# Performance work log

Measured on AMD Instinct MI355X. Metric: run time of the kernel, lower is better.

Reference implementation:

```python
"""Hybrid conditioned decoder trunk: DEPTH layers of (parallel-head-group token mixing + PEER channel mixing).

Inputs:
  x               (BATCH, SEQ, D_MODEL)  residual stream
  c               (BATCH, D_MODEL)       per-sequence conditioning vector
  rel_bias        (N_BUCKETS, N_Q_HEADS) T5 relative-position bias table, shared by all layers
  per-layer parameters stacked on a leading DEPTH axis (see setup_inputs)
Output:
  (BATCH, SEQ, D_MODEL)

Each layer:
  h   = RMSNorm(x) * (1 + scale1) + shift1                       (adaLN from c)
  P   = h @ W_in, columns split into head groups of three mixers:
        A: short gated conv      y = B * conv3(C * h_c)
        B: sliding-window GQA (window 128) + QK-norm + T5 bias + per-head sinks
        C: chunked spatial gating y = u * (tril(W_s) LN(v) + b) inside 128-position chunks
  x   = x + gate1 * (concat_g RMSNorm_g(y_g) @ W_out)
  h2  = RMSNorm(x) * (1 + scale2) + shift2
  x   = x + gate2 * PEER(h2)   (product-key retrieval over 128^2 single-neuron experts)
"""
import math
import jax, jax.numpy as jnp
from jax import lax
import numpy as np

D_MODEL = 1024
BATCH = 8
SEQ = 4096
DEPTH = 4

D_MIX = D_MODEL
HEAD_DIM = 64
N_Q_HEADS = 8
N_KV_HEADS = 2
GQA_GROUP = N_Q_HEADS // N_KV_HEADS
D_ATTN = N_Q_HEADS * HEAD_DIM
D_KV = N_KV_HEADS * HEAD_DIM
WINDOW = 128
ATT_BLOCK = 128
N_BUCKETS = 32
MAX_DISTANCE = 128
D_CONV = D_MIX // 4
CONV_WIDTH = 3
D_SGU = D_MIX // 4
SGU_GROUPS = 4
SGU_GROUP_DIM = D_SGU // SGU_GROUPS
SGU_CHUNK = 128
IN_SPLITS = (D_ATTN, D_KV, D_KV, D_CONV, D_CONV, D_CONV, D_SGU, D_SGU)
D_IN = D_ATTN + 2 * D_KV + 3 * D_CONV + 2 * D_SGU
PEER_HEADS = 8
PEER_TOPK = 16
N_KEYS = 128
N_EXPERTS = N_KEYS * N_KEYS
PEER_QDIM = 256
PEER_HALF = PEER_QDIM // 2
PEER_TOKEN_BLOCK = 128
EPS = 1e-6
NEG_INF = -1e30


def rms_norm(x, g):
    xf = x.astype(jnp.float32)
    y = xf * lax.rsqrt(jnp.mean(xf * xf, axis=-1, keepdims=True) + EPS)
    return (y * g.astype(jnp.float32)).astype(x.dtype)


def t5_causal_bucket(dist):
    max_exact = N_BUCKETS // 2
    d = jnp.maximum(dist, 0)
    log_ratio = jnp.log(jnp.maximum(d, 1).astype(jnp.float32) / max_exact) / math.log(MAX_DISTANCE / max_exact)
    large = max_exact + (log_ratio * (N_BUCKETS - max_exact)).astype(jnp.int32)
    large = jnp.minimum(large, N_BUCKETS - 1)
    return jnp.where(d < max_exact, d, large)


def sliding_window_attention(q, k, v, sink, rel_bias):
    B, S = q.shape[0], q.shape[1]
    nb = S // ATT_BLOCK
    qb = q.reshape(B, nb, ATT_BLOCK, N_KV_HEADS, GQA_GROUP, HEAD_DIM)
    kb = k.reshape(B, nb, ATT_BLOCK, N_KV_HEADS, HEAD_DIM)
    vb = v.reshape(B, nb, ATT_BLOCK, N_KV_HEADS, HEAD_DIM)

    def with_prev(t):
        prev = jnp.pad(t[:, :-1], ((0, 0), (1, 0), (0, 0), (0, 0), (0, 0)))
        return jnp.concatenate([prev, t], axis=2)

    kw, vw = with_prev(kb), with_prev(vb)
    logits = jnp.einsum('bnqkgd,bnskd->bnkgqs', qb, kw,
                        preferred_element_type=jnp.float32) * (HEAD_DIM ** -0.5)
    q_idx = jnp.arange(ATT_BLOCK)[:, None]
    s_idx = jnp.arange(2 * ATT_BLOCK)[None, :]
    dist = q_idx + ATT_BLOCK - s_idx
    in_window = (dist >= 0) & (dist < WINDOW)
    blk = jnp.arange(nb)[:, None, None]
    key_exists = (blk * ATT_BLOCK + s_idx[None] - ATT_BLOCK) >= 0
    mask = in_window[None] & key_exists
    bias = rel_bias.astype(jnp.float32)[t5_causal_bucket(dist)]
    bias = bias.transpose(2, 0, 1).reshape(N_KV_HEADS, GQA_GROUP, ATT_BLOCK, 2 * ATT_BLOCK)
    logits = jnp.where(mask[None, :, None, None], logits + bias, NEG_INF)
    sink_l = sink.astype(jnp.float32).reshape(1, 1, N_KV_HEADS, GQA_GROUP, 1, 1)
    m = jnp.maximum(jnp.max(logits, axis=-1, keepdims=True), sink_l)
    p = jnp.exp(logits - m)
    p = p / (jnp.sum(p, axis=-1, keepdims=True) + jnp.exp(sink_l - m))
    out = jnp.einsum('bnkgqs,bnskd->bnqkgd', p.astype(v.dtype), vw)
    return out.reshape(B, S, D_ATTN)


def short_conv_mixer(b_gate, c_gate, h, conv_w):
    S = h.shape[1]
    z = c_gate * h
    zp = jnp.pad(z, ((0, 0), (CONV_WIDTH - 1, 0), (0, 0)))
    conv = zp[:, 0:S] * conv_w[0]
    for j in range(1, CONV_WIDTH):
        conv = conv + zp[:, j:j + S] * conv_w[j]
    return b_gate * conv


def chunked_spatial_gating(u, v, w_s, b_s):
    B, S = u.shape[0], u.shape[1]
    nc = S // SGU_CHUNK
    vf = v.astype(jnp.float32).reshape(B, S, SGU_GROUPS, SGU_GROUP_DIM)
    mu = jnp.mean(vf, axis=-1, keepdims=True)
    var = jnp.mean(jnp.square(vf - mu), axis=-1, keepdims=True)
    vn = ((vf - mu) * lax.rsqrt(var + EPS)).astype(v.dtype)
    vn = vn.reshape(B, nc, SGU_CHUNK, SGU_GROUPS, SGU_GROUP_DIM)
    causal = jnp.tril(jnp.ones((SGU_CHUNK, SGU_CHUNK), dtype=w_s.dtype))
    w = w_s * causal[None]
    mixed = jnp.einsum('gts,bnsgc->bntgc', w, vn) + b_s.T[None, None, :, :, None]
    return u * mixed.reshape(B, S, D_SGU)


def peer_ffn(h, w_pq, sub_keys, expert_down, expert_up):
    B, S, D = h.shape
    tokens = h.reshape(-1, PEER_TOKEN_BLOCK, D)

    def block(t):
        T = t.shape[0]
        q = (t @ w_pq).reshape(T, PEER_HEADS, 2, PEER_HALF)
        s = jnp.einsum('thpk,hpnk->thpn', q, sub_keys, preferred_element_type=jnp.float32)
        top_s, top_i = lax.top_k(s, PEER_TOPK)
        cand_s = top_s[:, :, 0, :, None] + top_s[:, :, 1, None, :]
        cand_i = top_i[:, :, 0, :, None] * N_KEYS + top_i[:, :, 1, None, :]
        best_s, best_pos = lax.top_k(cand_s.reshape(T, PEER_HEADS, PEER_TOPK * PEER_TOPK), PEER_TOPK)
        experts = jnp.take_along_axis(cand_i.reshape(T, PEER_HEADS, PEER_TOPK * PEER_TOPK), best_pos, axis=-1)
        gate = jax.nn.softmax(best_s, axis=-1)
        u = expert_down[experts]
        act = jax.nn.gelu(jnp.einsum('td,thkd->thk', t, u, preferred_element_type=jnp.float32),
                          approximate=False)
        wgt = (gate * act).astype(t.dtype)
        vv = expert_up[experts]
        return jnp.einsum('thk,thkd->td', wgt, vv)

    return lax.map(block, tokens).reshape(B, S, D)


def hybrid_layer(x, c_act, rel_bias, w_ada, b_ada, norm1_g, norm2_g, w_in, q_norm_g, k_norm_g,
                 attn_sink, conv_w, sgu_w, sgu_b, out_norm_g, w_out, peer_wq, peer_sub_keys,
                 peer_down, peer_up):
    B, S = x.shape[0], x.shape[1]
    mod = (c_act @ w_ada + b_ada)[:, None, :]
    sh1, sc1, g1, sh2, sc2, g2 = jnp.split(mod, 6, axis=-1)
    h = rms_norm(x, norm1_g) * (1 + sc1) + sh1
    proj = h @ w_in
    split_pts = [int(i) for i in np.cumsum(IN_SPLITS)[:-1]]
    q, k, v, cb, cc, ch, su, sv = jnp.split(proj, split_pts, axis=-1)
    q = rms_norm(q.reshape(B, S, N_Q_HEADS, HEAD_DIM), q_norm_g)
    k = rms_norm(k.reshape(B, S, N_KV_HEADS, HEAD_DIM), k_norm_g)
    v = v.reshape(B, S, N_KV_HEADS, HEAD_DIM)
    y_attn = sliding_window_attention(q, k, v, attn_sink, rel_bias)
    y_conv = short_conv_mixer(cb, cc, ch, conv_w)
    y_sgu = chunked_spatial_gating(su, sv, sgu_w, sgu_b)
    ga, gc, gs = jnp.split(out_norm_g, [D_ATTN, D_ATTN + D_CONV])
    merged = jnp.concatenate([rms_norm(y_attn, ga), rms_norm(y_conv, gc), rms_norm(y_sgu, gs)], axis=-1)
    x = x + g1 * (merged @ w_out)
    h2 = rms_norm(x, norm2_g) * (1 + sc2) + sh2
    x = x + g2 * peer_ffn(h2, peer_wq, peer_sub_keys, peer_down, peer_up)
    return x


def setup_inputs(seed: int = 0) -> dict:
    key = jax.random.key(seed)
    ks = jax.random.split(key, 20)
    f32 = jnp.float32
    nrm = lambda k, shape, s: jax.random.normal(k, shape, f32) * s
    return {
        "x": nrm(ks[0], (BATCH, SEQ, D_MODEL), 1.0),
        "c": nrm(ks[1], (BATCH, D_MODEL), 1.0),
        "rel_bias": nrm(ks[2], (N_BUCKETS, N_Q_HEADS), 0.5),
        "w_ada": nrm(ks[3], (DEPTH, D_MODEL, 6 * D_MODEL), 0.5 * D_MODEL ** -0.5),
        "b_ada": nrm(ks[4], (DEPTH, 6 * D_MODEL), 0.02),
        "norm1_g": 1.0 + nrm(ks[5], (DEPTH, D_MODEL), 0.02),
        "norm2_g": 1.0 + nrm(ks[6], (DEPTH, D_MODEL), 0.02),
        "w_in": nrm(ks[7], (DEPTH, D_MODEL, D_IN), D_MODEL ** -0.5),
        "q_norm_g": 1.0 + nrm(ks[8], (DEPTH, HEAD_DIM), 0.02),
        "k_norm_g": 1.0 + nrm(ks[9], (DEPTH, HEAD_DIM), 0.02),
        "attn_sink": nrm(ks[10], (DEPTH, N_Q_HEADS), 0.5),
        "conv_w": nrm(ks[11], (DEPTH, CONV_WIDTH, D_CONV), CONV_WIDTH ** -0.5),
        "sgu_w": nrm(ks[12], (DEPTH, SGU_GROUPS, SGU_CHUNK, SGU_CHUNK), SGU_CHUNK ** -0.5),
        "sgu_b": 1.0 + nrm(ks[13], (DEPTH, SGU_GROUPS, SGU_CHUNK), 0.02),
        "out_norm_g": 1.0 + nrm(ks[14], (DEPTH, D_MIX), 0.02),
        "w_out": nrm(ks[15], (DEPTH, D_MIX, D_MODEL), D_MIX ** -0.5),
        "peer_wq": nrm(ks[16], (DEPTH, D_MODEL, PEER_HEADS * PEER_QDIM), D_MODEL ** -0.5),
        "peer_sub_keys": nrm(ks[17], (DEPTH, PEER_HEADS, 2, N_KEYS, PEER_HALF), PEER_HALF ** -0.5),
        "peer_down": nrm(ks[18], (DEPTH, N_EXPERTS, D_MODEL), D_MODEL ** -0.5),
        "peer_up": nrm(ks[19], (DEPTH, N_EXPERTS, D_MODEL), 0.5 * PEER_HEADS ** -0.5),
    }


def reference(x, c, rel_bias, w_ada, b_ada, norm1_g, norm2_g, w_in, q_norm_g, k_norm_g, attn_sink,
              conv_w, sgu_w, sgu_b, out_norm_g, w_out, peer_wq, peer_sub_keys, peer_down, peer_up):
    c_act = jax.nn.silu(c)
    for l in range(DEPTH):
        x = hybrid_layer(x, c_act, rel_bias, w_ada[l], b_ada[l], norm1_g[l], norm2_g[l], w_in[l],
                         q_norm_g[l], k_norm_g[l], attn_sink[l], conv_w[l], sgu_w[l], sgu_b[l],
                         out_norm_g[l], w_out[l], peer_wq[l], peer_sub_keys[l], peer_down[l], peer_up[l])
    return x
```

## Files before the change

kernel.hip:

```cpp
#include <hip/hip_runtime.h>
#include <cstdio>
#include <cstdint>
#include <hip/hip_cooperative_groups.h>
namespace cg = cooperative_groups;


namespace op {
#define DI __device__ __forceinline__
typedef unsigned short bf16_t;
typedef short bf16x8 __attribute__((ext_vector_type(8)));
typedef float f32x16 __attribute__((ext_vector_type(16)));
typedef float f32x2 __attribute__((ext_vector_type(2)));
typedef unsigned u32x4 __attribute__((ext_vector_type(4)));
typedef unsigned u32x2 __attribute__((ext_vector_type(2)));
typedef __bf16 bf16v2 __attribute__((ext_vector_type(2)));
constexpr int D = 1024, NB = 8, S = 4096, DEPTH = 4, T = NB * S, NTILE = T / 128;
constexpr float EPS = 1e-6f;
constexpr int PL_SEID = 0, PL_SWGT = 32768, PL_END = 98304, PL_RIDX = 98304;
constexpr int LDS_EPI = 32768, LDS_SSQ = 102400, LDS_RSTD1 = 110592, LDS_BIAS = 128 * 1024, LDS_BYTES = 132 * 1024;
constexpr int REP_GEMM = 1, REP_ROUTE = 1, REP_MIX = 1, REP_NORM = 1, REP_P0 = 1;
#define MFMA32(a, b, c) __builtin_amdgcn_mfma_f32_32x32x16_bf16((a), (b), (c), 0, 0, 0)

DI unsigned pk2(float lo, float hi) { f32x2 v = {lo, hi}; return __builtin_bit_cast(unsigned, __builtin_convertvector(v, bf16v2)); }
DI int opaque_v(int x) { asm volatile("" : "+v"(x)); return x; }
DI int opaque_s(int x) { asm volatile("" : "+s"(x)); return x; }
DI int crow(int reg, int hh) { return (reg & 3) + 8 * (reg >> 2) + 4 * hh; }
template <int CTRL> DI float dppf(float v) { return __int_as_float(__builtin_amdgcn_update_dpp(0, __float_as_int(v), CTRL, 0xf, 0xf, true)); }
template <int CTRL> DI int dppi(int v) { return __builtin_amdgcn_update_dpp(0, v, CTRL, 0xf, 0xf, true); }
DI float red16_sum(float v) { v += dppf<0xB1>(v); v += dppf<0x4E>(v); v += dppf<0x141>(v); v += dppf<0x140>(v); return v; }
DI float red16_max(float v) { v = fmaxf(v, dppf<0xB1>(v)); v = fmaxf(v, dppf<0x4E>(v)); v = fmaxf(v, dppf<0x141>(v)); v = fmaxf(v, dppf<0x140>(v)); return v; }
DI float x16_sum(float v) { auto s = __builtin_amdgcn_permlane16_swap(__float_as_uint(v), __float_as_uint(v), false, false); return __uint_as_float(s[0]) + __uint_as_float(s[1]); }
DI float x32_sum(float v) { auto s = __builtin_amdgcn_permlane32_swap(__float_as_uint(v), __float_as_uint(v), false, false); return __uint_as_float(s[0]) + __uint_as_float(s[1]); }
DI float x16_max(float v) { auto s = __builtin_amdgcn_permlane16_swap(__float_as_uint(v), __float_as_uint(v), false, false); return fmaxf(__uint_as_float(s[0]), __uint_as_float(s[1])); }
DI float x32_max(float v) { auto s = __builtin_amdgcn_permlane32_swap(__float_as_uint(v), __float_as_uint(v), false, false); return fmaxf(__uint_as_float(s[0]), __uint_as_float(s[1])); }
DI float red32_sum(float v) { return x16_sum(red16_sum(v)); }
DI float wave_sum(float v) { return x32_sum(x16_sum(red16_sum(v))); }
DI float wave_max(float v) { return x32_max(x16_max(red16_max(v))); }

DI int col_perm(int npos, int mode) {
    if (mode == 1 && npos >= 1024 && npos < 1536) { const int q = npos - 1024, w = q >> 6, nb = (q >> 5) & 1, r = q & 31; return (nb ? 1280 : 1024) + 32 * w + r; }
    return npos;
}
DI void conv_wfrag_item(const float* __restrict__ W, int N, int KB, bf16_t* __restrict__ WF, int gid, int mode) {
    const int l = gid & 63, kb = (gid >> 6) % KB, nbt = (gid >> 6) / KB, r = l & 31, hh = l >> 5;
    const int n = col_perm(nbt * 32 + r, mode);
    const float* p = W + (size_t)(kb * 16 + 8 * hh) * N + n;
    float v[8];
#pragma unroll
    for (int j = 0; j < 8; ++j) v[j] = p[(size_t)j * N];
    u32x4 o; o.x = pk2(v[0], v[1]); o.y = pk2(v[2], v[3]); o.z = pk2(v[4], v[5]); o.w = pk2(v[6], v[7]);
    *(u32x4*)(WF + (size_t)gid * 8) = o;
}

DI void norm_to_frag(const float* __restrict__ x, const float* __restrict__ g, const float* __restrict__ sh, const float* __restrict__ sc, bf16_t* __restrict__ hA, float* rstd_lds, int tile, int tid, bool have_rstd) {
    tid = opaque_v(tid); tile = opaque_s(tile);
    const int w = tid >> 6, lane = tid & 63;
    float cg[16], cs[16], ch[16];
#pragma unroll
    for (int j = 0; j < 2; ++j)
#pragma unroll
        for (int q = 0; q < 2; ++q) {
            const int c = 512 * j + 8 * lane + 4 * q;
            const float4 a = *(const float4*)(g + c), b = *(const float4*)(sc + c), d = *(const float4*)(sh + c);
            cg[8 * j + 4 * q] = a.x * (1.f + b.x); cg[8 * j + 4 * q + 1] = a.y * (1.f + b.y); cg[8 * j + 4 * q + 2] = a.z * (1.f + b.z); cg[8 * j + 4 * q + 3] = a.w * (1.f + b.w);
            ch[8 * j + 4 * q] = d.x; ch[8 * j + 4 * q + 1] = d.y; ch[8 * j + 4 * q + 2] = d.z; ch[8 * j + 4 * q + 3] = d.w;
            cs[8 * j + 4 * q] = 0.f; cs[8 * j + 4 * q + 1] = 0.f; cs[8 * j + 4 * q + 2] = 0.f; cs[8 * j + 4 * q + 3] = 0.f;
        }
    (void)cs;
#pragma unroll 8
    for (int rr = 0; rr < 16; ++rr) {
        const int row = w * 16 + rr;
        const float* xr = x + ((size_t)tile * 128 + row) * D + 8 * lane;
        float v[16];
#pragma unroll
        for (int j = 0; j < 2; ++j)
#pragma unroll
            for (int q = 0; q < 2; ++q) { const float4 a = *(const float4*)(xr + 512 * j + 4 * q); v[8 * j + 4 * q] = a.x; v[8 * j + 4 * q + 1] = a.y; v[8 * j + 4 * q + 2] = a.z; v[8 * j + 4 * q + 3] = a.w; }
        float r;
        if (have_rstd) r = rstd_lds[row];
        else {
            float ss = 0.f;
#pragma unroll
            for (int e = 0; e < 16; ++e) ss += v[e] * v[e];
            r = rsqrtf(wave_sum(ss) * (1.f / D) + EPS);
        }
        bf16_t* orow = hA + ((size_t)tile * 128 + row) * D + 8 * lane;
#pragma unroll
        for (int j = 0; j < 2; ++j) {
            u32x4 o;
            o.x = pk2(v[8 * j] * r * cg[8 * j] + ch[8 * j], v[8 * j + 1] * r * cg[8 * j + 1] + ch[8 * j + 1]);
            o.y = pk2(v[8 * j + 2] * r * cg[8 * j + 2] + ch[8 * j + 2], v[8 * j + 3] * r * cg[8 * j + 3] + ch[8 * j + 3]);
            o.z = pk2(v[8 * j + 4] * r * cg[8 * j + 4] + ch[8 * j + 4], v[8 * j + 5] * r * cg[8 * j + 5] + ch[8 * j + 5]);
            o.w = pk2(v[8 * j + 6] * r * cg[8 * j + 6] + ch[8 * j + 6], v[8 * j + 7] * r * cg[8 * j + 7] + ch[8 * j + 7]);
            *(u32x4*)(orow + 512 * j) = o;
        }
    }
}

template <int ORIENT>
DI void kloop(f32x16 (&acc)[4][2], const bf16_t* __restrict__ At, const bf16_t* __restrict__ W0, const bf16_t* __restrict__ W1, char* lds, int tid, int lane) {
    tid = opaque_v(tid); lane = opaque_v(lane);
#pragma unroll
    for (int mb = 0; mb < 4; ++mb)
#pragma unroll
        for (int nb = 0; nb < 2; ++nb)
#pragma unroll
            for (int i = 0; i < 16; ++i) acc[mb][nb][i] = 0.f;
    {
    const int c8_ = (tid >> 3) & 7, rowA_ = (tid >> 6) * 8 + (tid & 7);
    const u32x4* Ag = (const u32x4*)(At + (unsigned)(rowA_ * 1024 + c8_ * 8));
    const int ldsA_ = ((((c8_ >> 1) * 4 + (rowA_ >> 5)) * 64) + (rowA_ & 31) + 32 * (c8_ & 1)) * 16;
    const u32x4* W0g = (const u32x4*)W0 + lane;
    const u32x4* W1g = (const u32x4*)W1 + lane;
    u32x4 wq[4][2], arA[2], arB[2];
    arA[0] = Ag[0]; arA[1] = Ag[8192]; arB[0] = Ag[8]; arB[1] = Ag[8 + 8192];
#pragma unroll
    for (int kk = 0; kk < 4; ++kk) { wq[kk][0] = W0g[kk * 64]; wq[kk][1] = W1g[kk * 64]; }
    *(u32x4*)(lds + ldsA_) = arA[0]; *(u32x4*)(lds + ldsA_ + 2048) = arA[1];
    __syncthreads();
#define KL_ITER(KC, ARL, ARS) do { \
        char* cur = lds + ((KC) & 1) * 16384; \
        char* nxt = lds + (((KC) + 1) & 1) * 16384; \
        const int kn = (KC) < 15 ? (KC) + 1 : 15, k2 = (KC) < 14 ? (KC) + 2 : 15; \
        if ((KC) < 14) { ARL[0] = Ag[k2 * 8]; ARL[1] = Ag[k2 * 8 + 8192]; } \
        __builtin_amdgcn_sched_barrier(0); \
        _Pragma("unroll") for (int kk = 0; kk < 4; ++kk) { \
            bf16x8 afr[4]; \
            _Pragma("unroll") for (int mb = 0; mb < 4; ++mb) afr[mb] = *(const bf16x8*)(cur + ((kk * 4 + mb) * 64 + lane) * 16); \
            _Pragma("unroll") for (int mb = 0; mb < 4; ++mb) \
                _Pragma("unroll") for (int nb = 0; nb < 2; ++nb) { \
                    const bf16x8 wf = __builtin_bit_cast(bf16x8, wq[kk][nb]); \
                    if (ORIENT == 0) acc[mb][nb] = MFMA32(afr[mb], wf, acc[mb][nb]); \
                    else acc[mb][nb] = MFMA32(wf, afr[mb], acc[mb][nb]); \
                } \
            if ((KC) < 15) { wq[kk][0] = W0g[(kn * 4 + kk) * 64]; wq[kk][1] = W1g[(kn * 4 + kk) * 64]; } \
            __builtin_amdgcn_sched_barrier(0); \
        } \
        if ((KC) < 15) { *(u32x4*)(nxt + ldsA_) = ARS[0]; *(u32x4*)(nxt + ldsA_ + 2048) = ARS[1]; } \
        __syncthreads(); \
    } while (0)
    for (int kc = 0; kc < 16; kc += 2) { KL_ITER(kc, arA, arB); KL_ITER(kc + 1, arB, arA); }
#undef KL_ITER
    }
}

DI void epi_f32row(const f32x16 (&acc)[4][2], float* __restrict__ C, int tile, int col0, int lane) {
    lane = opaque_v(lane);
    const int r5 = lane & 31, hh = lane >> 5;
    const unsigned boff = (unsigned)((tile * 128 + 4 * hh) * 2048 + col0 + r5);
#pragma unroll
    for (int mb = 0; mb < 4; ++mb)
#pragma unroll
        for (int nb = 0; nb < 2; ++nb)
#pragma unroll
            for (int i = 0; i < 16; ++i)
                C[boff + (unsigned)((mb * 32 + (i & 3) + 8 * (i >> 2)) * 2048 + nb * 32)] = acc[mb][nb][i];
}
DI void epi_resid(const f32x16 (&acc)[4][2], const float* __restrict__ xin, float* __restrict__ xout, const float* __restrict__ gate_b, float* T  , float* ssq  , int tile, int col0, int lane) {
    lane = opaque_v(lane);
    const int r5 = lane & 31, hh = lane >> 5, rq = lane >> 4, c4 = (lane & 15) * 4;
    const float4 gv = *(const float4*)(gate_b + col0 + c4);
#pragma unroll
    for (int mb = 0; mb < 4; ++mb) {
#pragma unroll
        for (int nb = 0; nb < 2; ++nb)
#pragma unroll
            for (int i = 0; i < 16; ++i) T[((i & 3) + 8 * (i >> 2) + 4 * hh) * 68 + nb * 32 + r5] = acc[mb][nb][i];
        asm volatile("s_waitcnt lgkmcnt(0)" ::: "memory");
#pragma unroll
        for (int j = 0; j < 8; ++j) {
            const int row = rq + 4 * j;
            const float4 v = *(const float4*)(T + row * 68 + c4);
            const unsigned o = (unsigned)((tile * 128 + mb * 32 + row) * D + col0 + c4);
            float4 xv = *(const float4*)(xin + o);
            xv.x += gv.x * v.x; xv.y += gv.y * v.y; xv.z += gv.z * v.z; xv.w += gv.w * v.w;
            *(float4*)(xout + o) = xv;
            float ss = xv.x * xv.x + xv.y * xv.y + xv.z * xv.z + xv.w * xv.w;
            ss = red16_sum(ss);
            if ((lane & 15) == 0) ssq[mb * 32 + row] = ss;
        }
        asm volatile("s_waitcnt lgkmcnt(0)" ::: "memory");
    }
}

DI void epi_qpf(const f32x16 (&acc)[4][2], bf16_t* __restrict__ QPF, int tile, int ft0, int lane) {
    lane = opaque_v(lane);
#pragma unroll
    for (int nb = 0; nb < 2; ++nb)
#pragma unroll
        for (int s = 0; s < 2; ++s)
#pragma unroll
            for (int mb = 0; mb < 4; ++mb) {
                const f32x16& a = acc[mb][nb];
                u32x4 o; o.x = pk2(a[8 * s], a[8 * s + 1]); o.y = pk2(a[8 * s + 2], a[8 * s + 3]); o.z = pk2(a[8 * s + 4], a[8 * s + 5]); o.w = pk2(a[8 * s + 6], a[8 * s + 7]);
                *(u32x4*)(QPF + ((unsigned)((((tile * 64 + ft0 + nb) * 2 + s) * 4 + mb) * 64 + lane)) * 8) = o;
            }
}

DI void conv_keys_item(const float* __restrict__ K, bf16_t* __restrict__ KF, int gid) {
    const int lane = gid & 63, s = (gid >> 6) & 1, nbl = (gid >> 7) & 3, nt = (gid >> 9) & 3, hp = gid >> 11;
    const int r = lane & 31, hh = lane >> 5;
    const float* p = K + ((size_t)hp * 128 + nt * 32 + r) * 128 + nbl * 32 + 16 * s + 4 * hh;
    const float4 a = *(const float4*)p, b = *(const float4*)(p + 8);
    u32x4 o; o.x = pk2(a.x, a.y); o.y = pk2(a.z, a.w); o.z = pk2(b.x, b.y); o.w = pk2(b.z, b.w);
    *(u32x4*)(KF + (size_t)gid * 8) = o;
}

DI void conv_table_row(const float* __restrict__ src, unsigned char* __restrict__ dst, float* __restrict__ sc, int lane, bool as_int4) {
    const float4* p = (const float4*)src + lane * 4;
    float4 v[4];
    float m = 0.f;
#pragma unroll
    for (int j = 0; j < 4; ++j) { v[j] = p[j]; m = fmaxf(m, fmaxf(fmaxf(fabsf(v[j].x), fabsf(v[j].y)), fmaxf(fabsf(v[j].z), fabsf(v[j].w)))); }
    m = wave_max(m);
    float scale = m > 0.f ? m * (1.f / 6.f) : 1.f;
    if (as_int4) {
        float ss = 0.f;
#pragma unroll
        for (int j = 0; j < 4; ++j) ss += v[j].x * v[j].x + v[j].y * v[j].y + v[j].z * v[j].z + v[j].w * v[j].w;
        ss = wave_sum(ss);
        const float sg = sqrtf(ss * (1.f / 1024.f));
        scale = fmaxf(sg * (1.f / 2.8f), m * (1.f / 16.f));
        if (!(scale > 0.f)) scale = 1.f;
    }
    const float inv = 1.f / scale;
    u32x2 o;
    unsigned* op = (unsigned*)&o;
#pragma unroll
    for (int j = 0; j < 2; ++j) {
        const float f[8] = {v[2 * j].x, v[2 * j].y, v[2 * j].z, v[2 * j].w, v[2 * j + 1].x, v[2 * j + 1].y, v[2 * j + 1].z, v[2 * j + 1].w};
        unsigned wv = 0;
        if (as_int4) {
#pragma unroll
            for (int e = 0; e < 8; ++e) { int q = __float2int_rn(f[e] * inv); q = q < -7 ? -7 : (q > 7 ? 7 : q); wv |= ((unsigned)q & 15u) << (4 * e); }
        } else {
            wv = __builtin_amdgcn_cvt_scalef32_pk_fp4_f32(wv, f[0] * inv, f[1] * inv, 1.0f, 0);
            wv = __builtin_amdgcn_cvt_scalef32_pk_fp4_f32(wv, f[2] * inv, f[3] * inv, 1.0f, 1);
            wv = __builtin_amdgcn_cvt_scalef32_pk_fp4_f32(wv, f[4] * inv, f[5] * inv, 1.0f, 2);
            wv = __builtin_amdgcn_cvt_scalef32_pk_fp4_f32(wv, f[6] * inv, f[7] * inv, 1.0f, 3);
        }
        op[j] = wv;
    }
    *(u32x2*)(dst + lane * 8) = o;
    if (lane == 0) *sc = scale;
}

DI void ce_desc(int& a, int& b) { const int mx = a > b ? a : b, mn = a > b ? b : a; a = mx; b = mn; }
DI void sort16_desc(int (&v)[16]) {
#pragma unroll
    for (int k = 2; k <= 16; k <<= 1)
#pragma unroll
        for (int j = k >> 1; j > 0; j >>= 1)
#pragma unroll
            for (int i = 0; i < 16; ++i) {
                const int l = i ^ j;
                if (l > i) { if ((i & k) == 0) ce_desc(v[i], v[l]); else ce_desc(v[l], v[i]); }
            }
}
DI void bitonic_merge16_desc(int (&v)[16]) {
#pragma unroll
    for (int j = 8; j > 0; j >>= 1)
#pragma unroll
        for (int i = 0; i < 16; ++i) { const int l = i ^ j; if (l > i) ce_desc(v[i], v[l]); }
}
DI void merge_top16(int (&a)[16], const int (&b)[16]) {
#pragma unroll
    for (int i = 0; i < 16; ++i) a[i] = a[i] > b[15 - i] ? a[i] : b[15 - i];
    bitonic_merge16_desc(a);
}
DI int f2ord(float f) { int b = __float_as_int(f); return b ^ ((b >> 31) & 0x7fffffff); }
DI float ord2f(int k) { return __int_as_float(k ^ ((k >> 31) & 0x7fffffff)); }

DI void route_tile(const bf16_t* __restrict__ QPF, const bf16_t* __restrict__ KF, char* lds_lists, unsigned char* lds_idx  , int tile, int tid) {
    tid = opaque_v(tid); tile = opaque_s(tile);
    const int lane = tid & 63, w = __builtin_amdgcn_readfirstlane(tid >> 6);
    const int r5 = lane & 31, hh = lane >> 5;
    unsigned char* myidx = lds_idx + w * 1024;
    for (int task = w; task < 32; task += 8) {
        const int h = task >> 2, tt = task & 3;
        f32x16 acc[2][4];
#pragma unroll
        for (int p = 0; p < 2; ++p)
#pragma unroll
            for (int nt = 0; nt < 4; ++nt)
#pragma unroll
                for (int i = 0; i < 16; ++i) acc[p][nt][i] = 0.f;
        {
            bf16x8 bq[3], ak[3][4];
#define ROUTE_LOAD(buf, step) do { const int p_ = (step) >> 3, ks_ = (step) & 7; \
                bq[buf] = *(const bf16x8*)(QPF + ((unsigned)((((tile * 64 + h * 8 + p_ * 4 + (ks_ >> 1)) * 2 + (ks_ & 1)) * 4 + tt) * 64 + lane)) * 8); \
                _Pragma("unroll") for (int nt = 0; nt < 4; ++nt) ak[buf][nt] = *(const bf16x8*)(KF + ((unsigned)(((((h * 2 + p_) * 4 + nt) * 8 + ks_) * 64) + lane)) * 8); } while (0)
            ROUTE_LOAD(0, 0);
            ROUTE_LOAD(1, 1);
#pragma unroll
            for (int step = 0; step < 16; ++step) {
                if (step < 14) ROUTE_LOAD((step + 2) % 3, step + 2);
#pragma unroll
                for (int nt = 0; nt < 4; ++nt) acc[step >> 3][nt] = MFMA32(ak[step % 3][nt], bq[step % 3], acc[step >> 3][nt]);
                __builtin_amdgcn_sched_barrier(0);
            }
#undef ROUTE_LOAD
        }
        int g[8][16];
#pragma unroll
        for (int nt = 0; nt < 4; ++nt)
#pragma unroll
            for (int i = 0; i < 16; ++i) {
                const unsigned a = __float_as_uint(acc[0][nt][i]), b = __float_as_uint(acc[1][nt][i]);
                auto sw = __builtin_amdgcn_permlane32_swap(a, b, false, false);
                const int n0 = nt * 32 + (i & 3) + 8 * (i >> 2);
                g[nt * 2 + (i >> 3)][i & 7] = (f2ord(__uint_as_float(sw[0])) & ~127) | n0;
                g[nt * 2 + (i >> 3)][8 + (i & 7)] = (f2ord(__uint_as_float(sw[1])) & ~127) | (n0 + 4);
            }
#pragma unroll
        for (int q = 0; q < 8; ++q) sort16_desc(g[q]);
        merge_top16(g[0], g[1]); merge_top16(g[2], g[3]); merge_top16(g[4], g[5]); merge_top16(g[6], g[7]);
        merge_top16(g[0], g[2]); merge_top16(g[4], g[6]);
        merge_top16(g[0], g[4]);
        {
            u32x4 pk;
            unsigned* pp = (unsigned*)&pk;
#pragma unroll
            for (int q = 0; q < 4; ++q) pp[q] = (unsigned)(g[0][4 * q] & 127) | ((unsigned)(g[0][4 * q + 1] & 127) << 8) | ((unsigned)(g[0][4 * q + 2] & 127) << 16) | ((unsigned)(g[0][4 * q + 3] & 127) << 24);
            *(u32x4*)(myidx + lane * 16) = pk;
        }
        float f0[16], f1[16];
#pragma unroll
        for (int i = 0; i < 16; ++i) {
            const unsigned a = (unsigned)g[0][i], b = a;
            auto sw = __builtin_amdgcn_permlane32_swap(a, b, false, false);
            f0[i] = ord2f((int)sw[0] & ~127); f1[i] = ord2f((int)sw[1] & ~127);
        }
        int c0[16], c1[16], c2[16], c3[16];
#pragma unroll
        for (int j = 0; j < 16; ++j) c0[j] = (f2ord(f0[0] + f1[j]) & ~255) | j;
#pragma unroll
        for (int i = 1; i < 16; ++i) c1[i - 1] = (f2ord(f0[i] + f1[0]) & ~255) | (i << 4);
        c1[15] = (int)0x80000000;
#define CK(i, j) ((f2ord(f0[i] + f1[j]) & ~255) | ((i) << 4) | (j))
        c2[0] = CK(1, 1); c2[1] = CK(1, 2); c2[2] = CK(1, 3); c2[3] = CK(1, 4); c2[4] = CK(1, 5); c2[5] = CK(1, 6); c2[6] = CK(1, 7);
        c2[7] = CK(2, 1); c2[8] = CK(2, 2); c2[9] = CK(2, 3); c2[10] = CK(2, 4);
        c2[11] = CK(3, 1); c2[12] = CK(3, 2); c2[13] = CK(3, 3);
        c2[14] = CK(4, 1); c2[15] = CK(4, 2);
        c3[0] = CK(5, 1); c3[1] = CK(6, 1); c3[2] = CK(7, 1);
#undef CK
#pragma unroll
        for (int q = 3; q < 16; ++q) c3[q] = (int)0x80000000;
        sort16_desc(c2);
        ce_desc(c3[0], c3[1]); ce_desc(c3[1], c3[2]); ce_desc(c3[0], c3[1]);
        merge_top16(c0, c1); merge_top16(c2, c3); merge_top16(c0, c2);
        float bs[16], den = 0.f;
#pragma unroll
        for (int i = 0; i < 16; ++i) { bs[i] = __expf(ord2f(c0[i] & ~255) - ord2f(c0[0] & ~255)); den += bs[i]; }
        const float rden = 1.f / den;
        asm volatile("s_waitcnt lgkmcnt(0)" ::: "memory");
#pragma unroll
        for (int q = 0; q < 8; ++q) {
            const int key = (int)__builtin_amdgcn_permlane32_swap((unsigned)c0[q], (unsigned)c0[8 + q], false, false)[0];
            const float gv = __uint_as_float(__builtin_amdgcn_permlane32_swap(__float_as_uint(bs[q]), __float_as_uint(bs[8 + q]), false, false)[0]) * rden;
            const int i = (key >> 4) & 15, j = key & 15;
            const int e = (int)myidx[r5 * 16 + i] * 128 + (int)myidx[(32 + r5) * 16 + j];
            const int tokl = tt * 32 + r5;
            ((unsigned short*)(lds_lists + PL_SEID))[tokl * 128 + h * 16 + 8 * hh + q] = (unsigned short)e;
            ((float*)(lds_lists + PL_SWGT))[tokl * 128 + h * 16 + 8 * hh + q] = gv;
        }
        asm volatile("s_waitcnt lgkmcnt(0)" ::: "memory");
    }
}

DI void unpack_h2(const bf16_t* __restrict__ hA, int t, int lane, f32x2 (&hv)[8]) {
    const int tile = t >> 7, row = t & 127, mb = row >> 5, r5 = row & 31;
    const bf16_t* hp = hA + ((unsigned)(((tile * 64 + lane) * 4 + mb) * 64 + r5)) * 8;
    const u32x4 ha = *(const u32x4*)hp, hb = *(const u32x4*)(hp + 32 * 8);
    const unsigned hw[8] = {ha.x, ha.y, ha.z, ha.w, hb.x, hb.y, hb.z, hb.w};
#pragma unroll
    for (int q = 0; q < 8; ++q) { hv[q].x = __uint_as_float(hw[q] << 16); hv[q].y = __uint_as_float(hw[q] & 0xffff0000u); }
}
typedef _Float16 h16x2 __attribute__((ext_vector_type(2)));
DI h16x2 fp4h(unsigned w, int sel) {
    return sel == 0 ? __builtin_amdgcn_cvt_scalef32_pk_f16_fp4(w, 1.0f, 0) : sel == 1 ? __builtin_amdgcn_cvt_scalef32_pk_f16_fp4(w, 1.0f, 1)
         : sel == 2 ? __builtin_amdgcn_cvt_scalef32_pk_f16_fp4(w, 1.0f, 2) : __builtin_amdgcn_cvt_scalef32_pk_f16_fp4(w, 1.0f, 3);
}
DI unsigned rowoff_lo(unsigned pr, unsigned k512, unsigned lane8) { unsigned r; asm("v_mad_u32_u16 %0, %1, %2, %3" : "=v"(r) : "v"(pr), "s"(k512), "v"(lane8)); return r; }
DI unsigned rowoff_hi(unsigned pr, unsigned k512, unsigned lane8) { unsigned r; asm("v_mad_u32_u16 %0, %1, %2, %3 op_sel:[1,0,0,0]" : "=v"(r) : "v"(pr), "s"(k512), "v"(lane8)); return r; }
DI void stage_token(const int* __restrict__ ridx, const float* __restrict__ rgate, char* lds, int t, int tloc, int lane) {
    lane = opaque_v(lane); t = opaque_s(t);
    unsigned short* seid = (unsigned short*)(lds + PL_SEID) + tloc * 128;
    float* swgt = (float*)(lds + PL_SWGT) + tloc * 128;
    seid[lane] = (unsigned short)ridx[(unsigned)(t * 128 + lane)]; seid[64 + lane] = (unsigned short)ridx[(unsigned)(t * 128 + 64 + lane)];
    swgt[lane] = rgate[(unsigned)(t * 128 + lane)]; swgt[64 + lane] = rgate[(unsigned)(t * 128 + 64 + lane)];
}
DI void peer_down_wave(const bf16_t* __restrict__ hA, char* lds, const unsigned char* __restrict__ TBd, const float* __restrict__ SC, int tile, int w, int lane) {
    lane = opaque_v(lane);
    const unsigned lane8 = (unsigned)lane * 8u;
    const int myu = ((lane >> 5) & 1) * 8 + ((lane >> 4) & 1) * 4 + ((lane >> 3) & 1) * 2 + ((lane >> 2) & 1);
    const unsigned short* seid = (const unsigned short*)(lds + PL_SEID) + w * 16 * 128;
    float* swgt = (float*)(lds + PL_SWGT) + w * 16 * 128;
    u32x4 haN, hbN;
    { const bf16_t* hp0 = hA + (unsigned)((tile * 128 + w * 16) * 1024 + lane * 16); haN = *(const u32x4*)hp0; hbN = *(const u32x4*)(hp0 + 8); }
    u32x2 R[2][16];
    f32x2 scv[2];
    u32x4 ID[2];
#define DOWN_IDS(P_) do { ID[0] = *(const u32x4*)(seid + (P_)); ID[1] = *(const u32x4*)(seid + (P_) + 8); } while (0)
#define DOWN_LOADS(buf, P_) do { _Pragma("unroll") for (int u_ = 0; u_ < 16; ++u_) { const unsigned pr_ = ID[u_ >> 3][(u_ >> 1) & 3]; \
        const unsigned off_ = (u_ & 1) ? rowoff_hi(pr_, 512u, lane8) : rowoff_lo(pr_, 512u, lane8); R[buf][u_] = *(const u32x2*)(TBd + off_); } \
        scv[buf] = *(const f32x2*)(SC + (unsigned)seid[(P_) + myu] * 2u); } while (0)
    DOWN_IDS(0); DOWN_LOADS(0, 0); DOWN_IDS(16);
#pragma unroll 1
    for (int tl = 0; tl < 16; ++tl) {
        const int t = tile * 128 + w * 16 + tl;
        float* gp = swgt + tl * 128;
        const u32x4 ha = haN, hb = hbN;
        const int tn = tl < 15 ? tl + 1 : tl;
        { const bf16_t* hp = hA + (unsigned)((t - tl + tn) * 1024 + lane * 16); haN = *(const u32x4*)hp; hbN = *(const u32x4*)(hp + 8); }
        unsigned hhi[2], hlo[2];
        float hscale;
        {
            const unsigned hw[8] = {ha.x, ha.y, ha.z, ha.w, hb.x, hb.y, hb.z, hb.w};
            float hf[16];
            float m = 0.f;
#pragma unroll
            for (int q = 0; q < 8; ++q) { hf[2 * q] = __uint_as_float(hw[q] << 16); hf[2 * q + 1] = __uint_as_float(hw[q] & 0xffff0000u); m = fmaxf(m, fmaxf(fabsf(hf[2 * q]), fabsf(hf[2 * q + 1]))); }
            m = wave_max(m);
            hscale = m > 0.f ? m * (1.f / 119.f) : 1.f;
            const float inv = 1.f / hscale;
            hhi[0] = hhi[1] = hlo[0] = hlo[1] = 0u;
#pragma unroll
            for (int e = 0; e < 16; ++e) {
                const int hq = __float2int_rn(hf[e] * inv);
                const int lo = ((hq + 8) & 15) - 8, hi = (hq - lo) >> 4;
                hlo[e >> 3] |= ((unsigned)lo & 15u) << (4 * (e & 7));
                hhi[e >> 3] |= ((unsigned)hi & 15u) << (4 * (e & 7));
            }
        }
#pragma unroll
        for (int bt = 0; bt < 8; ++bt) {
            const int cur = bt & 1, nxt = cur ^ 1;
            const int p1 = bt < 7 ? tl * 128 + (bt + 1) * 16 : tn * 128;
            const int p2 = bt < 6 ? tl * 128 + (bt + 2) * 16 : tn * 128 + (bt - 6) * 16;
            DOWN_LOADS(nxt, p1);
            DOWN_IDS(p2);
            __builtin_amdgcn_sched_barrier(0);
            int part[16];
#pragma unroll
            for (int u = 0; u < 16; ++u) {
                int shi = __builtin_amdgcn_sdot8((int)R[cur][u].x, (int)hhi[0], 0, false);
                shi = __builtin_amdgcn_sdot8((int)R[cur][u].y, (int)hhi[1], shi, false);
                int slo = __builtin_amdgcn_sdot8((int)R[cur][u].x, (int)hlo[0], 0, false);
                slo = __builtin_amdgcn_sdot8((int)R[cur][u].y, (int)hlo[1], slo, false);
                part[u] = shi * 16 + slo;
            }
            int r8[8], r4[4], r2[2], r1;
            {
                const bool b3 = (lane & 8) != 0, b2 = (lane & 4) != 0;
#pragma unroll
                for (int q = 0; q < 8; ++q) { auto sw = __builtin_amdgcn_permlane32_swap((unsigned)part[q], (unsigned)part[q + 8], false, false); r8[q] = (int)sw[0] + (int)sw[1]; }
#pragma unroll
                for (int q = 0; q < 4; ++q) { auto sw = __builtin_amdgcn_permlane16_swap((unsigned)r8[q], (unsigned)r8[q + 4], false, false); r4[q] = (int)sw[0] + (int)sw[1]; }
#pragma unroll
                for (int q = 0; q < 2; ++q) { const int keep = b3 ? r4[q + 2] : r4[q], give = b3 ? r4[q] : r4[q + 2]; r2[q] = keep + dppi<0x128>(give); }
                { const int keep = b2 ? r2[1] : r2[0], give = b2 ? r2[0] : r2[1]; r1 = keep + dppi<0x141>(give); }
                r1 += dppi<0x4E>(r1); r1 += dppi<0xB1>(r1);
            }
            if ((lane & 3) == 0) {
                const float a = (float)r1 * (scv[cur].x * hscale);
                const float wv_ = gp[bt * 16 + myu] * (0.5f * a * (1.f + erff(a * 0.70710678118654752f))) * scv[cur].y;
                ((unsigned*)gp)[bt * 16 + myu] = (unsigned)__builtin_bit_cast(unsigned short, (_Float16)wv_);
            }
        }
    }
#undef DOWN_IDS
#undef DOWN_LOADS
}
DI void peer_up_wave(char* lds, const unsigned char* __restrict__ TBu, const float* __restrict__ g2b, float* __restrict__ x, int tile, int w, int lane,
                     bf16_t* __restrict__ hAn, const float* __restrict__ g1n, const float* __restrict__ sh1n, const float* __restrict__ sc1n) {
    lane = opaque_v(lane);
    const unsigned lane8 = (unsigned)lane * 8u;
    const unsigned short* seid = (const unsigned short*)(lds + PL_SEID) + w * 16 * 128;
    const unsigned* swgt = (const unsigned*)(lds + PL_SWGT) + w * 16 * 128;
    u32x2 RA[16], RB[16];
    u32x4 ID[2], WA[4], WB[4];
#define UP_IDS(P_) do { ID[0] = *(const u32x4*)(seid + (P_)); ID[1] = *(const u32x4*)(seid + (P_) + 8); } while (0)
#define UP_WTS(W, P_) do { _Pragma("unroll") for (int q_ = 0; q_ < 4; ++q_) W[q_] = *(const u32x4*)(swgt + (P_) + 4 * q_); } while (0)
#define UP_LOADS(R) do { _Pragma("unroll") for (int u_ = 0; u_ < 16; ++u_) { const unsigned pr_ = ID[u_ >> 3][(u_ >> 1) & 3]; \
        const unsigned off_ = (u_ & 1) ? rowoff_hi(pr_, 512u, lane8) : rowoff_lo(pr_, 512u, lane8); R[u_] = *(const u32x2*)(TBu + off_); } } while (0)
#define UP_COMPUTE(R, W, K) do { _Pragma("unroll") for (int u_ = 0; u_ < 16; ++u_) { \
        const unsigned wd_ = W[u_ >> 2][u_ & 3]; const h16x2 wp_ = __builtin_bit_cast(h16x2, wd_); const h16x2 w2_ = (h16x2){wp_.x, wp_.x}; \
        _Pragma("unroll") for (int q_ = 0; q_ < 4; ++q_) { acc[K][q_] = __builtin_elementwise_fma(w2_, fp4h(R[u_].x, q_), acc[K][q_]); acc[K][4 + q_] = __builtin_elementwise_fma(w2_, fp4h(R[u_].y, q_), acc[K][4 + q_]); } } } while (0)
    UP_IDS(0); UP_LOADS(RA); UP_IDS(16); UP_WTS(WA, 0);
    float4 gv[4];
#pragma unroll
    for (int q = 0; q < 4; ++q) gv[q] = ((const float4*)(g2b + lane * 16))[q];
    float4 cg[4], ch[4];
#pragma unroll
    for (int q = 0; q < 4; ++q) {
        cg[q] = (float4){0.f, 0.f, 0.f, 0.f}; ch[q] = cg[q];
        if (hAn) { const float4 a = ((const float4*)(g1n + lane * 16))[q], b = ((const float4*)(sc1n + lane * 16))[q]; ch[q] = ((const float4*)(sh1n + lane * 16))[q];
                   cg[q].x = a.x * (1.f + b.x); cg[q].y = a.y * (1.f + b.y); cg[q].z = a.z * (1.f + b.z); cg[q].w = a.w * (1.f + b.w); }
    }
#pragma unroll 1
    for (int tk = 0; tk < 16; ++tk) {
        const int tn = tk < 15 ? tk + 1 : 15;
        float4* xp = (float4*)(x + (size_t)(unsigned)((tile * 128 + w * 16 + tk) * D + lane * 16));
        float4 xv[4];
#pragma unroll
        for (int q = 0; q < 4; ++q) xv[q] = xp[q];
        h16x2 acc[1][8];
#pragma unroll
        for (int q = 0; q < 8; ++q) acc[0][q] = (h16x2){(_Float16)0.f, (_Float16)0.f};
#pragma unroll 1
        for (int i = 0; i < 4; ++i) {
            const int pa = tk * 128 + i * 32;
            const int pn = i < 3 ? pa + 32 : tn * 128;
            UP_LOADS(RB); UP_WTS(WB, pa + 16); UP_IDS(pn);
            __builtin_amdgcn_sched_barrier(0);
            UP_COMPUTE(RA, WA, 0);
            UP_LOADS(RA); UP_WTS(WA, pn); UP_IDS(pn + 16);
            __builtin_amdgcn_sched_barrier(0);
            UP_COMPUTE(RB, WB, 0);
        }
        float ssx = 0.f;
#pragma unroll
        for (int q = 0; q < 4; ++q) {
            xv[q].x += gv[q].x * (float)acc[0][2 * q].x; xv[q].y += gv[q].y * (float)acc[0][2 * q].y; xv[q].z += gv[q].z * (float)acc[0][2 * q + 1].x; xv[q].w += gv[q].w * (float)acc[0][2 * q + 1].y;
            xp[q] = xv[q];
            ssx += xv[q].x * xv[q].x + xv[q].y * xv[q].y + xv[q].z * xv[q].z + xv[q].w * xv[q].w;
        }
        ssx = wave_sum(ssx);
        if (hAn) {
            const float rs = rsqrtf(ssx * (1.f / D) + EPS);
            bf16_t* orow = hAn + (size_t)(unsigned)((tile * 128 + w * 16 + tk) * D + lane * 16);
#pragma unroll
            for (int j = 0; j < 2; ++j) {
                u32x4 o;
                o.x = pk2(xv[2 * j].x * rs * cg[2 * j].x + ch[2 * j].x, xv[2 * j].y * rs * cg[2 * j].y + ch[2 * j].y);
                o.y = pk2(xv[2 * j].z * rs * cg[2 * j].z + ch[2 * j].z, xv[2 * j].w * rs * cg[2 * j].w + ch[2 * j].w);
                o.z = pk2(xv[2 * j + 1].x * rs * cg[2 * j + 1].x + ch[2 * j + 1].x, xv[2 * j + 1].y * rs * cg[2 * j + 1].y + ch[2 * j + 1].y);
                o.w = pk2(xv[2 * j + 1].z * rs * cg[2 * j + 1].z + ch[2 * j + 1].z, xv[2 * j + 1].w * rs * cg[2 * j + 1].w + ch[2 * j + 1].w);
                *(u32x4*)(orow + 8 * j) = o;
            }
        }
    }
#undef UP_IDS
#undef UP_WTS
#undef UP_LOADS
#undef UP_COMPUTE
}

DI void epi_qk(f32x16 (&acc)[4][2], const float* __restrict__ gain, float scale, bf16_t* __restrict__ dst, int lane) {
    lane = opaque_v(lane);
    const int hh = lane >> 5;
    float gv[2][16];
#pragma unroll
    for (int nb = 0; nb < 2; ++nb)
#pragma unroll
        for (int i = 0; i < 16; ++i) gv[nb][i] = gain[nb * 32 + (i & 3) + 8 * (i >> 2) + 4 * hh] * scale;
#pragma unroll
    for (int mb = 0; mb < 4; ++mb) {
        float ss = 0.f;
#pragma unroll
        for (int nb = 0; nb < 2; ++nb)
#pragma unroll
            for (int i = 0; i < 16; ++i) ss += acc[mb][nb][i] * acc[mb][nb][i];
        ss = x32_sum(ss);
        const float r = rsqrtf(ss * (1.f / 64.f) + EPS);
#pragma unroll
        for (int nb = 0; nb < 2; ++nb)
#pragma unroll
            for (int s = 0; s < 2; ++s) {
                const f32x16& a = acc[mb][nb];
                u32x4 o;
                o.x = pk2(a[8 * s] * r * gv[nb][8 * s], a[8 * s + 1] * r * gv[nb][8 * s + 1]);
                o.y = pk2(a[8 * s + 2] * r * gv[nb][8 * s + 2], a[8 * s + 3] * r * gv[nb][8 * s + 3]);
                o.z = pk2(a[8 * s + 4] * r * gv[nb][8 * s + 4], a[8 * s + 5] * r * gv[nb][8 * s + 5]);
                o.w = pk2(a[8 * s + 6] * r * gv[nb][8 * s + 6], a[8 * s + 7] * r * gv[nb][8 * s + 7]);
                *(u32x4*)(dst + ((unsigned)(((nb * 2 + s) * 4 + mb) * 64 + lane)) * 8) = o;
            }
    }
}
DI void epi_v(const f32x16 (&acc)[4][2], bf16_t* __restrict__ dst, int lane) {
    lane = opaque_v(lane);
#pragma unroll
    for (int nb = 0; nb < 2; ++nb)
#pragma unroll
        for (int mb = 0; mb < 4; ++mb)
#pragma unroll
            for (int s = 0; s < 2; ++s) {
                const f32x16& a = acc[mb][nb];
                u32x4 o; o.x = pk2(a[8 * s], a[8 * s + 1]); o.y = pk2(a[8 * s + 2], a[8 * s + 3]); o.z = pk2(a[8 * s + 4], a[8 * s + 5]); o.w = pk2(a[8 * s + 6], a[8 * s + 7]);
                *(u32x4*)(dst + ((unsigned)(((nb * 4 + mb) * 2 + s) * 64 + lane)) * 8) = o;
            }
}
DI void epi_row(const f32x16 (&acc)[4][2], bf16_t* __restrict__ dst, int ld, int lane) {
    lane = opaque_v(lane);
    const int r5 = lane & 31, hh = lane >> 5;
#pragma unroll
    for (int mb = 0; mb < 4; ++mb)
#pragma unroll
        for (int nb = 0; nb < 2; ++nb)
#pragma unroll
            for (int gq = 0; gq < 4; ++gq) {
                const f32x16& a = acc[mb][nb];
                u32x2 o; o.x = pk2(a[4 * gq], a[4 * gq + 1]); o.y = pk2(a[4 * gq + 2], a[4 * gq + 3]);
                *(u32x2*)(dst + (unsigned)((mb * 32 + r5) * ld + nb * 32 + 8 * gq + 4 * hh)) = o;
            }
}
DI void epi_z(const f32x16 (&acc)[4][2], bf16_t* __restrict__ dst, int lane) {
    lane = opaque_v(lane);
    const int r5 = lane & 31, hh = lane >> 5;
#pragma unroll
    for (int mb = 0; mb < 4; ++mb)
#pragma unroll
        for (int gq = 0; gq < 4; ++gq) {
            const f32x16 &a = acc[mb][0], &b = acc[mb][1];
            u32x2 o; o.x = pk2(a[4 * gq] * b[4 * gq], a[4 * gq + 1] * b[4 * gq + 1]); o.y = pk2(a[4 * gq + 2] * b[4 * gq + 2], a[4 * gq + 3] * b[4 * gq + 3]);
            *(u32x2*)(dst + (unsigned)((mb * 32 + r5) * 256 + 8 * gq + 4 * hh)) = o;
        }
}
DI void epi_su_park(const f32x16 (&acc)[4][2], unsigned* lds_su, int lane) {
    lane = opaque_v(lane);
#pragma unroll
// ... 486 lines not shown
```

Baseline: 4.320 ms.

## Double-buffer LDS A-fragments in GEMM and batch PEER-down GELU epilogue per token

The GEMM K-loop now prefetches the next kk slice of A fragments from LDS while MFMAs run on the current one, which hides LDS read latency at the cost of more registers. In the PEER down-projection, the per-bt scale loads and GELU epilogue, which ran on one lane in four, are replaced by one batched epilogue after the 8 expert blocks. That epilogue spreads the work across all four lane slots, two experts per lane. The int4 dot chain is also reordered so the high partial sum feeds straight into the low accumulation, dropping a separate multiply-add.

```diff
diff --git a/kernel.hip b/kernel.hip
--- a/kernel.hip
+++ b/kernel.hip
@@ -124,14 +124,15 @@
         const int kn = (KC) < 15 ? (KC) + 1 : 15, k2 = (KC) < 14 ? (KC) + 2 : 15; \
         if ((KC) < 14) { ARL[0] = Ag[k2 * 8]; ARL[1] = Ag[k2 * 8 + 8192]; } \
         __builtin_amdgcn_sched_barrier(0); \
+        bf16x8 afr[2][4]; \
+        _Pragma("unroll") for (int mb = 0; mb < 4; ++mb) afr[0][mb] = *(const bf16x8*)(cur + ((0 * 4 + mb) * 64 + lane) * 16); \
         _Pragma("unroll") for (int kk = 0; kk < 4; ++kk) { \
-            bf16x8 afr[4]; \
-            _Pragma("unroll") for (int mb = 0; mb < 4; ++mb) afr[mb] = *(const bf16x8*)(cur + ((kk * 4 + mb) * 64 + lane) * 16); \
+            if (kk < 3) { _Pragma("unroll") for (int mb = 0; mb < 4; ++mb) afr[(kk + 1) & 1][mb] = *(const bf16x8*)(cur + (((kk + 1) * 4 + mb) * 64 + lane) * 16); } \
             _Pragma("unroll") for (int mb = 0; mb < 4; ++mb) \
                 _Pragma("unroll") for (int nb = 0; nb < 2; ++nb) { \
                     const bf16x8 wf = __builtin_bit_cast(bf16x8, wq[kk][nb]); \
-                    if (ORIENT == 0) acc[mb][nb] = MFMA32(afr[mb], wf, acc[mb][nb]); \
-                    else acc[mb][nb] = MFMA32(wf, afr[mb], acc[mb][nb]); \
+                    if (ORIENT == 0) acc[mb][nb] = MFMA32(afr[kk & 1][mb], wf, acc[mb][nb]); \
+                    else acc[mb][nb] = MFMA32(wf, afr[kk & 1][mb], acc[mb][nb]); \
                 } \
             if ((KC) < 15) { wq[kk][0] = W0g[(kn * 4 + kk) * 64]; wq[kk][1] = W1g[(kn * 4 + kk) * 64]; } \
             __builtin_amdgcn_sched_barrier(0); \
@@ -383,6 +384,7 @@
 }
 DI unsigned rowoff_lo(unsigned pr, unsigned k512, unsigned lane8) { unsigned r; asm("v_mad_u32_u16 %0, %1, %2, %3" : "=v"(r) : "v"(pr), "s"(k512), "v"(lane8)); return r; }
 DI unsigned rowoff_hi(unsigned pr, unsigned k512, unsigned lane8) { unsigned r; asm("v_mad_u32_u16 %0, %1, %2, %3 op_sel:[1,0,0,0]" : "=v"(r) : "v"(pr), "s"(k512), "v"(lane8)); return r; }
+DI int dot8z(int a, int b) { int r; asm("v_dot8_i32_i4 %0, %1, %2, 0" : "=v"(r) : "v"(a), "v"(b)); return r; }
 DI void stage_token(const int* __restrict__ ridx, const float* __restrict__ rgate, char* lds, int t, int tloc, int lane) {
     lane = opaque_v(lane); t = opaque_s(t);
     unsigned short* seid = (unsigned short*)(lds + PL_SEID) + tloc * 128;
@@ -399,12 +401,10 @@
     u32x4 haN, hbN;
     { const bf16_t* hp0 = hA + (unsigned)((tile * 128 + w * 16) * 1024 + lane * 16); haN = *(const u32x4*)hp0; hbN = *(const u32x4*)(hp0 + 8); }
     u32x2 R[2][16];
-    f32x2 scv[2];
     u32x4 ID[2];
 #define DOWN_IDS(P_) do { ID[0] = *(const u32x4*)(seid + (P_)); ID[1] = *(const u32x4*)(seid + (P_) + 8); } while (0)
 #define DOWN_LOADS(buf, P_) do { _Pragma("unroll") for (int u_ = 0; u_ < 16; ++u_) { const unsigned pr_ = ID[u_ >> 3][(u_ >> 1) & 3]; \
-        const unsigned off_ = (u_ & 1) ? rowoff_hi(pr_, 512u, lane8) : rowoff_lo(pr_, 512u, lane8); R[buf][u_] = *(const u32x2*)(TBd + off_); } \
-        scv[buf] = *(const f32x2*)(SC + (unsigned)seid[(P_) + myu] * 2u); } while (0)
+        const unsigned off_ = (u_ & 1) ? rowoff_hi(pr_, 512u, lane8) : rowoff_lo(pr_, 512u, lane8); R[buf][u_] = *(const u32x2*)(TBd + off_); } } while (0)
     DOWN_IDS(0); DOWN_LOADS(0, 0); DOWN_IDS(16);
 #pragma unroll 1
     for (int tl = 0; tl < 16; ++tl) {
@@ -412,6 +412,9 @@
         float* gp = swgt + tl * 128;
         const u32x4 ha = haN, hb = hbN;
         const int tn = tl < 15 ? tl + 1 : tl;
+        const int pa_ = tl * 128 + (lane & 3) * 32 + myu;
+        const f32x2 scA = *(const f32x2*)(SC + (unsigned)seid[pa_] * 2u), scB = *(const f32x2*)(SC + (unsigned)seid[pa_ + 16] * 2u);
+        int rs[8];
         { const bf16_t* hp = hA + (unsigned)((t - tl + tn) * 1024 + lane * 16); haN = *(const u32x4*)hp; hbN = *(const u32x4*)(hp + 8); }
         unsigned hhi[2], hlo[2];
         float hscale;
@@ -444,11 +447,11 @@
             int part[16];
 #pragma unroll
             for (int u = 0; u < 16; ++u) {
-                int shi = __builtin_amdgcn_sdot8((int)R[cur][u].x, (int)hhi[0], 0, false);
+                int shi = dot8z((int)R[cur][u].x, (int)hhi[0]);
                 shi = __builtin_amdgcn_sdot8((int)R[cur][u].y, (int)hhi[1], shi, false);
-                int slo = __builtin_amdgcn_sdot8((int)R[cur][u].x, (int)hlo[0], 0, false);
-                slo = __builtin_amdgcn_sdot8((int)R[cur][u].y, (int)hlo[1], slo, false);
-                part[u] = shi * 16 + slo;
+                int p_ = shi << 4;
+                p_ = __builtin_amdgcn_sdot8((int)R[cur][u].x, (int)hlo[0], p_, false);
+                part[u] = __builtin_amdgcn_sdot8((int)R[cur][u].y, (int)hlo[1], p_, false);
             }
             int r8[8], r4[4], r2[2], r1;
             {
@@ -462,11 +465,18 @@
                 { const int keep = b2 ? r2[1] : r2[0], give = b2 ? r2[0] : r2[1]; r1 = keep + dppi<0x141>(give); }
                 r1 += dppi<0x4E>(r1); r1 += dppi<0xB1>(r1);
             }
-            if ((lane & 3) == 0) {
-                const float a = (float)r1 * (scv[cur].x * hscale);
-                const float wv_ = gp[bt * 16 + myu] * (0.5f * a * (1.f + erff(a * 0.70710678118654752f))) * scv[cur].y;
-                ((unsigned*)gp)[bt * 16 + myu] = (unsigned)__builtin_bit_cast(unsigned short, (_Float16)wv_);
-            }
+            rs[bt] = r1;
+        }
+        {
+            const int j_ = lane & 3;
+            const int ra = j_ == 0 ? rs[0] : j_ == 1 ? rs[2] : j_ == 2 ? rs[4] : rs[6];
+            const int rb = j_ == 0 ? rs[1] : j_ == 1 ? rs[3] : j_ == 2 ? rs[5] : rs[7];
+            float* gq = gp + j_ * 32 + myu;
+            const float a0 = (float)ra * (scA.x * hscale), a1 = (float)rb * (scB.x * hscale);
+            const float w0 = gq[0] * (0.5f * a0 * (1.f + erff(a0 * 0.70710678118654752f))) * scA.y;
+            const float w1 = gq[16] * (0.5f * a1 * (1.f + erff(a1 * 0.70710678118654752f))) * scB.y;
+            ((unsigned*)gq)[0] = (unsigned)__builtin_bit_cast(unsigned short, (_Float16)w0);
+            ((unsigned*)gq)[16] = (unsigned)__builtin_bit_cast(unsigned short, (_Float16)w1);
         }
     }
 #undef DOWN_IDS
```

Measured after the change: 4.234 ms. -2.0%, faster.
